# Kernel tuning notes

Hardware: AMD Instinct MI355X
Metric: run time of the kernel (lower is better)

Reference implementation:

```python
"""Two-layer hybrid decoder trunk (YOCO-style dual path).

Layer pattern (DEPTH=2): [A] short gated convolution layer, then [B] forgetting-attention layer.
Every layer: macaron pair of half-step SwiGLU FFNs around the token mixer, each sub-layer wrapped
in sandwich RMSNorm (pre-norm on the input, post-norm on the output, post-norm output added to the
residual; FFN halves added with weight 1/2).
The B layers do not project their own keys/values: one shared K, V and per-head forget-gate
cumulative log-decay are computed once from the residual stream after the last A layer
(including its second FFN) and reused by every B layer, which keeps only its own query/output-gate
and output projections.

Inputs: x (BATCH, SEQ, D_MODEL) float32 plus weights. Output: (BATCH, SEQ, D_MODEL).
"""
import math
import jax, jax.numpy as jnp
from jax import lax

D_MODEL = 1024
BATCH = 16
SEQ = 2048
DEPTH = 2

N_A = max(1, DEPTH // 2)
N_B = DEPTH - N_A
N_HEADS = 16
HEAD_DIM = D_MODEL // N_HEADS
D_FF = 2816
CONV_WIDTH = 3
Q_BLOCK = 128
RMS_EPS = 1e-6


def rms_norm(x, g):
    xf = x.astype(jnp.float32)
    y = xf * lax.rsqrt(jnp.mean(xf * xf, axis=-1, keepdims=True) + RMS_EPS)
    return (y * g.astype(jnp.float32)).astype(x.dtype)


def swiglu(x, w_in, w_out):
    gate, up = jnp.split(x @ w_in, 2, axis=-1)
    return (jax.nn.silu(gate) * up) @ w_out


def short_conv_mixer(x, w_in, conv_k, w_out):
    b_gate, c_gate, h = jnp.split(x @ w_in, 3, axis=-1)
    u = c_gate * h
    y = lax.conv_general_dilated(
        u, conv_k[:, None, :].astype(u.dtype),
        window_strides=(1,), padding=[(CONV_WIDTH - 1, 0)],
        dimension_numbers=("NWC", "WIO", "NWC"),
        feature_group_count=D_MODEL)
    return (b_gate * y) @ w_out


def shared_kv(x, kv_g, kv_w, forget_b):
    bsz, seq, _ = x.shape
    p = rms_norm(x, kv_g) @ kv_w
    k = p[..., :D_MODEL].reshape(bsz, seq, N_HEADS, HEAD_DIM).transpose(0, 2, 1, 3)
    v = p[..., D_MODEL:2 * D_MODEL].reshape(bsz, seq, N_HEADS, HEAD_DIM).transpose(0, 2, 1, 3)
    f_logit = (p[..., 2 * D_MODEL:] + forget_b).astype(jnp.float32)
    log_f = jax.nn.log_sigmoid(f_logit)
    c = jnp.cumsum(log_f, axis=1).transpose(0, 2, 1)
    return k, v, c


def forgetting_attention(x, k, v, c, w_qg, w_o):
    bsz, seq, _ = x.shape
    n_blk = seq // Q_BLOCK
    q, gate = jnp.split(x @ w_qg, 2, axis=-1)
    q = q.reshape(bsz, seq, N_HEADS, HEAD_DIM).transpose(0, 2, 1, 3)
    q_blocks = q.reshape(bsz, N_HEADS, n_blk, Q_BLOCK, HEAD_DIM).transpose(2, 0, 1, 3, 4)
    c_blocks = c.reshape(bsz, N_HEADS, n_blk, Q_BLOCK).transpose(2, 0, 1, 3)
    k_pos = jnp.arange(seq)
    scale = 1.0 / math.sqrt(HEAD_DIM)

    def attend_block(args):
        qb, cb, i = args
        s = jnp.einsum("bhqd,bhkd->bhqk", qb, k, preferred_element_type=jnp.float32) * scale
        s = s + cb[..., None] - c[:, :, None, :]
        q_pos = i * Q_BLOCK + jnp.arange(Q_BLOCK)
        s = jnp.where(k_pos[None, :] <= q_pos[:, None], s, -jnp.inf)
        p = jax.nn.softmax(s, axis=-1)
        return jnp.einsum("bhqk,bhkd->bhqd", p.astype(v.dtype), v)

    o = lax.map(attend_block, (q_blocks, c_blocks, jnp.arange(n_blk)))
    o = o.transpose(1, 0, 3, 2, 4).reshape(bsz, seq, D_MODEL)
    return (jax.nn.sigmoid(gate) * o) @ w_o


def setup_inputs(seed: int = 0) -> dict:
    key = jax.random.key(seed)
    ks = jax.random.split(key, 24)
    f32 = jnp.float32

    def w(k, shape, fan_in):
        return jax.random.normal(k, shape, f32) * fan_in ** -0.5

    def gain(k, shape):
        return 1.0 + 0.05 * jax.random.normal(k, shape, f32)

    return {
        "x": jax.random.normal(ks[0], (BATCH, SEQ, D_MODEL), f32),
        "ffn1_pre_g": gain(ks[1], (DEPTH, D_MODEL)),
        "ffn1_post_g": gain(ks[2], (DEPTH, D_MODEL)),
        "ffn1_w_in": w(ks[3], (DEPTH, D_MODEL, 2 * D_FF), D_MODEL),
        "ffn1_w_out": w(ks[4], (DEPTH, D_FF, D_MODEL), D_FF),
        "mix_pre_g": gain(ks[5], (DEPTH, D_MODEL)),
        "mix_post_g": gain(ks[6], (DEPTH, D_MODEL)),
        "ffn2_pre_g": gain(ks[7], (DEPTH, D_MODEL)),
        "ffn2_post_g": gain(ks[8], (DEPTH, D_MODEL)),
        "ffn2_w_in": w(ks[9], (DEPTH, D_MODEL, 2 * D_FF), D_MODEL),
        "ffn2_w_out": w(ks[10], (DEPTH, D_FF, D_MODEL), D_FF),
        "conv_w_in": w(ks[11], (N_A, D_MODEL, 3 * D_MODEL), D_MODEL),
        "conv_k": w(ks[12], (N_A, CONV_WIDTH, D_MODEL), CONV_WIDTH),
        "conv_w_out": w(ks[13], (N_A, D_MODEL, D_MODEL), D_MODEL),
        "kv_g": gain(ks[14], (D_MODEL,)),
        "kv_w": w(ks[15], (D_MODEL, 2 * D_MODEL + N_HEADS), D_MODEL),
        "forget_b": jax.random.uniform(ks[16], (N_HEADS,), f32, 1.0, 3.0),
        "attn_w_qg": w(ks[17], (N_B, D_MODEL, 2 * D_MODEL), D_MODEL),
        "attn_w_o": w(ks[18], (N_B, D_MODEL, D_MODEL), D_MODEL),
    }


def reference(x, ffn1_pre_g, ffn1_post_g, ffn1_w_in, ffn1_w_out, mix_pre_g, mix_post_g,
              ffn2_pre_g, ffn2_post_g, ffn2_w_in, ffn2_w_out, conv_w_in, conv_k, conv_w_out,
              kv_g, kv_w, forget_b, attn_w_qg, attn_w_o):
    k = v = c = None
    for l in range(DEPTH):
        if l == N_A:
            k, v, c = shared_kv(x, kv_g, kv_w, forget_b)
        h = swiglu(rms_norm(x, ffn1_pre_g[l]), ffn1_w_in[l], ffn1_w_out[l])
        x = x + 0.5 * rms_norm(h, ffn1_post_g[l])
        xn = rms_norm(x, mix_pre_g[l])
        if l < N_A:
            m = short_conv_mixer(xn, conv_w_in[l], conv_k[l], conv_w_out[l])
        else:
            j = l - N_A
            m = forgetting_attention(xn, k, v, c, attn_w_qg[j], attn_w_o[j])
        x = x + rms_norm(m, mix_post_g[l])
        h = swiglu(rms_norm(x, ffn2_pre_g[l]), ffn2_w_in[l], ffn2_w_out[l])
        x = x + 0.5 * rms_norm(h, ffn2_post_g[l])
    return x
```

## Files before the change

kernel.hip:

```cpp
#include <hip/hip_runtime.h>
#include <hip/hip_cooperative_groups.h>
#include <cstdio>
#include <cstdint>
namespace cg = cooperative_groups;
namespace pg8 {
#define PG8_LAS __attribute__((address_space(3)))
typedef unsigned short bf16_t;
typedef short bf16x8 __attribute__((ext_vector_type(8)));
typedef float f32x4 __attribute__((ext_vector_type(4)));
typedef unsigned u32x4 __attribute__((ext_vector_type(4)));
constexpr int BM = 256, BK = 64, HALF = 128, HTB = HALF * BK * 2  , STAGE_BYTES = 8 * HTB, NXCD = 8, WGM = 8;

__host__ __device__ __forceinline__ int lds_byte(int r, int c) { const int st = (r >> 4) * 2 + (c >> 5), rr = r & 15, cc = c & 31, ob = rr * 64 + cc * 2; return st * 1024 + (ob ^ (((ob >> 9) & 1) << 5)); }
__host__ __device__ __forceinline__ void stage_rc(int b, int& R, int& C) { const int st = b / 1024, sb = b % 1024, swz = sb ^ (((sb >> 9) & 1) << 5); R = (st >> 1) * 16 + swz / 64; C = (st & 1) * 32 + (swz % 64) / 2; }
__host__ __device__ __forceinline__ int perm32(int rho) { const int n = rho >> 4, i = rho & 15; return 8 * (i >> 2) + 4 * n + (i & 3); }

struct Unit { int pm, pn; };
struct Gemm { const bf16_t* A; const bf16_t* Bt; int M, N, K; };

struct StaticOrder {
    int nM, nN, nwg, G, c;
    __host__ __device__ void init(int M, int N, int G_, int c_) { nM = M / BM; nN = N / BM; nwg = nM * nN; G = G_; c = c_; }
    __host__ __device__ bool next(int i, Unit& u) const {
        const long L = (long)i * G + c; if (L >= nwg) return false;
// ... 314 lines not shown
  #pragma unroll
  for(int d0=0;d0<4;++d0)qr[d0]=*reinterpret_cast<const bf16x8*>(&Qw[(long)r32*DM+d0*16+hi*8]);
  float mhat=0.f,l_reg=0.f;f32x16 o[2];o[0]=f32x16{};o[1]=f32x16{};
  const int qrel=wid*QBLK+r32;
  #define CMASK(P0,P1,t) do{int jb_=(t)-(NT-4); if(jb_>=0)cmask(P0,P1,jb_,qrel,hi);}while(0)
  bool resc=false;
  #define START(P0,P1) do{ const float rm=rowmax(P0,P1); resc=false; \
    { const float dl=rm; mhat=fadd_s(mhat,dl); \
      _Pragma("unroll") for(int r=0;r<16;++r){P0[r]=fsub_s(P0[r],dl);P1[r]=fsub_s(P1[r],dl);} \
      } \
    _Pragma("unroll") for(int r=0;r<16;++r)P0[r]=__builtin_amdgcn_exp2f(P0[r]); }while(0)
  #define RESC() do{ if(resc){ asm volatile("s_waitcnt lgkmcnt(0)":::"memory"); \
      _Pragma("unroll") for(int d_=0;d_<2;++d_) _Pragma("unroll") for(int r=0;r<16;++r)o[d_][r]*=wsf[crow(r,hi)]; } }while(0)
  f32x16 pA0,pA1,pB0,pB1;
  int sl_prev=0,sl_cur=0,sl_next=SLOTB;
  #define ROT() do{sl_prev=sl_cur;sl_cur=sl_next;sl_next=(sl_next==(NSLOT-1)*SLOTB)?0:sl_next+SLOTB;}while(0)
  DMA_K(2,2*SLOTB);
  WAIT_BAR(3);
  CINIT(pA0,pA1,0);
  qkt(pA0,pA1,Kbase,qr,r32,hi);asm volatile("s_nop 15\n\ts_nop 7":"+v"(pA0),"+v"(pA1));CMASK(pA0,pA1,0);
  START(pA0,pA1);
  _Pragma("unroll") for(int r=0;r<16;++r)pA1[r]=__builtin_amdgcn_exp2f(pA1[r]);
  WAIT_BAR(0);
  DMA_K(3,0);DMA_V(1,SLOTB);
  ROT();
  kload8(kf,kp0+sl_cur);
  WAIT_BAR(2);
  s16x4 vlo[8],vhi[8]; u32x4 pw0,pw1,pw2,pw3;
  #define PKW(P,B) cvtpk_s(P[B],P[B+1])
  #define PAF(k) __builtin_bit_cast(bf16x8,pw##k)
  #define VFR(i) (bf16x8){vlo[i][0],vlo[i][1],vlo[i][2],vlo[i][3],vhi[i][0],vhi[i][1],vhi[i][2],vhi[i][3]}
  #define PIN(x) asm volatile("":"+v"(x))
  #define MX3(a,b,c) __builtin_fmaxf(__builtin_fmaxf((a),(b)),(c))
  #define GAPA(MF,A0,A1,A2,A3,W0,W1,PW) do{ MF; sacc+=A0; sacc+=A1; sacc+=A2; sacc+=A3; PIN(sacc); W0; W1; PIN(PW); SBAR(); }while(0)
  #define EX(v) __builtin_amdgcn_exp2f(v)
  #define GAPB(MF,X,B) do{ MF; X[B]=EX(X[B]); X[B+1]=EX(X[B+1]); X[B+2]=EX(X[B+2]); X[B+3]=EX(X[B+3]); PIN(X); SBAR(); }while(0)
  #define VRD(i) do{ vlo[i]=vtr(vp_+(((i)>>2)*4096+((i)&3)*1024)); vhi[i]=vtr(vp_+(((i)>>2)*4096+((i)&3)*1024+512)); }while(0)
  #define KRD(G,j) do{ if(G){ kload2(kf,kp0+sl_next,j); SBAR(); } }while(0)
  #define STEP(C0,C1,P0,P1,t,GK,GV,GL) do{ SBAR(); CINIT(C0,C1,t); SBAR(); \
    const lds_cptr vp_=vp0+sl_prev; \
    VRD(0); SBAR(); float sacc=(P0[0]+P0[1]); \
    GAPA(C0=__builtin_amdgcn_mfma_f32_32x32x16_bf16(kf[0],qr[0],C0,0,0,0), P0[2],P0[3],P0[4],P0[5],     pw0[0]=PKW(P0,0), pw0[1]=PKW(P0,2), pw0); \
    VRD(4); SBAR(); GAPA(C1=__builtin_amdgcn_mfma_f32_32x32x16_bf16(kf[1],qr[0],C1,0,0,0), P0[6],P0[7],P0[8],P0[9],     pw0[2]=PKW(P0,4), pw0[3]=PKW(P0,6), pw0); \
    VRD(1); SBAR(); GAPA(C0=__builtin_amdgcn_mfma_f32_32x32x16_bf16(kf[2],qr[1],C0,0,0,0),   P0[10],P0[11],P0[12],P0[13], pw1[0]=PKW(P0,8), pw1[1]=PKW(P0,10), pw1); \
    VRD(5); SBAR(); GAPA(C1=__builtin_amdgcn_mfma_f32_32x32x16_bf16(kf[3],qr[1],C1,0,0,0),   P0[14],P0[15],P1[0],P1[1],   pw1[2]=PKW(P0,12),pw1[3]=PKW(P0,14), pw1); \
    VRD(2); SBAR(); GAPA(C0=__builtin_amdgcn_mfma_f32_32x32x16_bf16(kf[4],qr[2],C0,0,0,0),   P1[2],P1[3],P1[4],P1[5],     pw2[0]=PKW(P1,0), pw2[1]=PKW(P1,2), pw2); \
    VRD(6); SBAR(); GAPA(C1=__builtin_amdgcn_mfma_f32_32x32x16_bf16(kf[5],qr[2],C1,0,0,0),   P1[6],P1[7],P1[8],P1[9],     pw2[2]=PKW(P1,4), pw2[3]=PKW(P1,6), pw2); \
    VRD(3); SBAR(); GAPA(C0=__builtin_amdgcn_mfma_f32_32x32x16_bf16(kf[6],qr[3],C0,0,0,0),   P1[10],P1[11],P1[12],P1[13], pw3[0]=PKW(P1,8), pw3[1]=PKW(P1,10), pw3); \
    VRD(7); SBAR(); GAPA(C1=__builtin_amdgcn_mfma_f32_32x32x16_bf16(kf[7],qr[3],C1,0,0,0),   P1[14],P1[15],0.f,0.f,       pw3[2]=PKW(P1,12),pw3[3]=PKW(P1,14), pw3); \
    l_reg+=sacc; \
    if(GK){DMA_K((t)+3,sl_cur);} if(GV){DMA_V((t)+1,sl_next);} \
    CMASK(C0,C1,t); \
    { float a=MX3(C0[0],C0[1],C1[0]),b=MX3(C0[2],C0[3],C1[1]); a=MX3(a,C1[2],C1[3]); \
      _Pragma("unroll") for(int r=4;r<16;r+=4){a=MX3(a,C0[r],C0[r+1]);b=MX3(b,C0[r+2],C0[r+3]);a=MX3(a,C1[r],C1[r+1]);b=MX3(b,C1[r+2],C1[r+3]);} \
      float rm=__builtin_fmaxf(a,b); { auto rr=__builtin_amdgcn_permlane32_swap(__float_as_uint(rm),__float_as_uint(rm),false,false); rm=__builtin_fmaxf(__uint_as_float(rr[0]),__uint_as_float(rr[1])); } \
      resc=false; \
      if(__builtin_expect(__any(rm>(float)THRL),0)){ const float dl=__builtin_fmaxf(rm,0.f); mhat+=dl; \
        _Pragma("unroll") for(int r=0;r<16;++r){C0[r]-=dl;C1[r]-=dl;} \
        const float f=__builtin_amdgcn_exp2f(-dl); l_reg*=f; if(hi==0)wsf[r32]=f; resc=true; } } \
    SBAR(); \
    GAPB(o[0]=__builtin_amdgcn_mfma_f32_32x32x16_bf16(PAF(0),VFR(0),o[0],0,0,0), C0,0); \
    GAPB(o[1]=__builtin_amdgcn_mfma_f32_32x32x16_bf16(PAF(0),VFR(4),o[1],0,0,0), C0,4); \
    KRD(GL,0); GAPB(o[0]=__builtin_amdgcn_mfma_f32_32x32x16_bf16(PAF(1),VFR(1),o[0],0,0,0), C0,8); \
    KRD(GL,1); GAPB(o[1]=__builtin_amdgcn_mfma_f32_32x32x16_bf16(PAF(1),VFR(5),o[1],0,0,0), C0,12); \
    KRD(GL,2); GAPB(o[0]=__builtin_amdgcn_mfma_f32_32x32x16_bf16(PAF(2),VFR(2),o[0],0,0,0), C1,0); \
    KRD(GL,3); GAPB(o[1]=__builtin_amdgcn_mfma_f32_32x32x16_bf16(PAF(2),VFR(6),o[1],0,0,0), C1,4); \
    GAPB(o[0]=__builtin_amdgcn_mfma_f32_32x32x16_bf16(PAF(3),VFR(3),o[0],0,0,0), C1,8); \
    GAPB(o[1]=__builtin_amdgcn_mfma_f32_32x32x16_bf16(PAF(3),VFR(7),o[1],0,0,0), C1,12); \
    }while(0)
  int t=1;
  #undef CMASK
  #define CMASK(P0,P1,t) do{}while(0)
  for(;t+5<NT;t+=2){
    STEP(pB0,pB1,pA0,pA1,t,true,true,true);     WAIT_BAR(2); RESC(); ROT();
    STEP(pA0,pA1,pB0,pB1,t+1,true,true,true);   WAIT_BAR(2); RESC(); ROT();
  }
  #undef CMASK
  #define CMASK(P0,P1,t) do{int jb_=(t)-(NT-4); if(jb_>=0)cmask(P0,P1,jb_,qrel,hi);}while(0)
  #define ENDW(tt) do{ if((tt)+3<NT){WAIT_BAR(2);} else if((tt)+2<NT){WAIT_BAR(1);} else {WAIT_BAR(0);} }while(0)
  for(;t+1<NT;t+=2){
    STEP(pB0,pB1,pA0,pA1,t,(t+3<NT),(t+1<NT),(t+1<NT));       ENDW(t);   RESC(); ROT();
    STEP(pA0,pA1,pB0,pB1,t+1,(t+4<NT),(t+2<NT),(t+2<NT));     ENDW(t+1); RESC(); ROT();
  }
  STEP(pB0,pB1,pA0,pA1,NT-1,false,false,false); RESC();
  { float sacc=pB0[0]+pB0[1]; _Pragma("unroll") for(int r=2;r<16;++r)sacc+=pB0[r]; _Pragma("unroll") for(int r=0;r<16;++r)sacc+=pB1[r]; l_reg+=sacc;
    pw0=(u32x4){PKW(pB0,0),PKW(pB0,2),PKW(pB0,4),PKW(pB0,6)};pw1=(u32x4){PKW(pB0,8),PKW(pB0,10),PKW(pB0,12),PKW(pB0,14)};pw2=(u32x4){PKW(pB1,0),PKW(pB1,2),PKW(pB1,4),PKW(pB1,6)};pw3=(u32x4){PKW(pB1,8),PKW(pB1,10),PKW(pB1,12),PKW(pB1,14)};
    SBAR(); pv(o,vb0+sl_cur,PAF(0),PAF(1),PAF(2),PAF(3)); }
  #undef PKW
  #undef PAF
  #undef VFR
  #undef PIN
  #undef MX3
  #undef GAPA
  #undef GAPB
  #undef EX
  #undef VRD
  #undef KRD
  #undef STEP
  #undef ENDW
  {auto rr=__builtin_amdgcn_permlane32_swap(__float_as_uint(l_reg),__float_as_uint(l_reg),false,false);l_reg=__uint_as_float(rr[0])+__uint_as_float(rr[1]);}
  if(hi==0)wsf[32+r32]=l_reg;asm volatile("s_waitcnt lgkmcnt(0)":::"memory");
  float rli[16];
  #pragma unroll
  for(int r=0;r<16;++r)rli[r]=__builtin_amdgcn_rcpf(wsf[32+crow(r,hi)]);
  bf16*Ow=O+(rowbase+q0+wid*QBLK)*DM+h*D;
  { bf16*stg=(bf16*)(shm+LDS_OST)+wid*2048;
    #pragma unroll
    for(int r=0;r<16;++r){const int orow=crow(r,hi);
      #pragma unroll
      for(int d0=0;d0<2;++d0)stg[orow*64+d0*32+r32]=__float2bfloat16(o[d0][r]*rli[r]);}
    asm volatile("s_waitcnt lgkmcnt(0)":::"memory");
    const bf16*Gw=GT+(rowbase+q0+wid*QBLK)*DM+h*D;
    u32x4 gv[4];
    #pragma unroll
    for(int i=0;i<4;++i){const int row=i*8+(lane>>3),ch=lane&7; gv[i]=*(const u32x4*)(Gw+(long)row*DM+ch*8);}
    #pragma unroll
    for(int i=0;i<4;++i){const int row=i*8+(lane>>3),ch=lane&7; u32x4 v=*(const u32x4*)(stg+row*64+ch*8);
      #pragma unroll
      for(int e=0;e<4;++e){ const float o0=__uint_as_float(v[e]<<16)*__uint_as_float(gv[i][e]<<16), o1=__uint_as_float(v[e]&0xffff0000u)*__uint_as_float(gv[i][e]&0xffff0000u); v[e]=cvtpk_s(o0,o1); }
      ATTN_STORE16(Ow+(long)row*DM+ch*8,v);} }
  asm volatile("s_waitcnt lgkmcnt(0)\n\ts_barrier":::"memory");
  #undef CINIT
  #undef DMA_K
  #undef DMA_V
  #undef CMASK
  #undef START
  #undef RESC
  #undef ROT
}
constexpr int ATTN_LDS_BYTES=LDS_BYTES;
struct AttnTensors { const bf16* Q; const bf16* K; const bf16* V; bf16* O; const bf16* G; const float* C2; };
struct AttnUnit { int bh; int qb; };
struct StaticOrder {
  int vcu, G;
  __device__ __forceinline__ explicit StaticOrder(int grid,int block):vcu((grid%8==0)?(block%8)*(grid/8)+block/8:block),G(grid){}
  __device__ __forceinline__ bool next(int i,AttnUnit&u)const{ const int bh=vcu+(i>>3)*G; if(bh>=BATCH*NHEAD)return false; u.bh=bh; u.qb=7-(i&7); return true; }
  __device__ __forceinline__ void a_ready(const AttnUnit&)const{}
  __device__ __forceinline__ void done(const AttnUnit&)const{}
};
template<class Sched,int THRL=8> __device__ __forceinline__ void attn_phase(char*lds,const AttnTensors&T,const Sched&S,const int tid){
  AttnUnit u;
  for(int i=0;S.next(i,u);++i){ S.a_ready(u); attn_unit<THRL>(u.bh/NHEAD,u.bh%NHEAD,u.qb,T.Q,T.K,T.V,T.O,T.G,T.C2,(i&7)==0,lds,tid); S.done(u); }
}
#undef SBAR
#undef WAIT_BAR
}
constexpr int NWAVES = 8;
constexpr int BATCH = 16, SEQ = 2048, D = 1024, NH = 16, FF = 2816, FF2 = 2 * FF;
constexpr int M = BATCH * SEQ;
constexpr int NKV = 2304;
constexpr float RMS_EPS = 1e-6f;
static_assert(attn_body::BATCH == BATCH && attn_body::SEQ == SEQ && attn_body::DM == D, "attention body geometry");
constexpr size_t MiB = 1u << 20;
constexpr size_t WS_WFI = 2 * MiB;
constexpr size_t WS_WFO = 46 * MiB;
constexpr size_t WS_WCI = 68 * MiB;
constexpr size_t WS_WCO = 74 * MiB;
constexpr size_t WS_WKV = 76 * MiB;
constexpr size_t WS_WQG = 81 * MiB;
constexpr size_t WS_WO = 85 * MiB;
constexpr size_t WS_FL = 88 * MiB;
constexpr size_t WS_C2 = 90 * MiB;
constexpr size_t WS_RS = 92 * MiB;
constexpr size_t WS_XH = 96 * MiB;
constexpr size_t WS_R = 160 * MiB;
constexpr size_t WS_K = 352 * MiB, WS_V = 416 * MiB, WS_END = 480 * MiB;
static_assert(WS_WFI + 4 * (size_t)FF2 * D * 2 <= WS_WFO && WS_WFO + 4 * (size_t)D * FF * 2 <= WS_WCI && WS_WKV + (size_t)NKV * D * 2 <= WS_WQG && WS_R + (size_t)M * FF * 2 <= WS_K, "d_ws map");
constexpr int RING_BYTES = 131072, LDS_BYTES = 147456;
static_assert(attn_body::ATTN_LDS_BYTES <= RING_BYTES && pg8::STAGE_BYTES <= RING_BYTES, "LDS map");

#define GAS __attribute__((address_space(1)))
#define LAS __attribute__((address_space(3)))
typedef unsigned short bf16;
typedef unsigned v4u __attribute__((ext_vector_type(4)));
typedef unsigned v2u __attribute__((ext_vector_type(2)));
typedef float f32x4 __attribute__((ext_vector_type(4)));
#define LDS_WAIT() asm volatile("s_waitcnt lgkmcnt(0)" ::: "memory")
__device__ __forceinline__ unsigned f2bf(float f) { unsigned u = __builtin_bit_cast(unsigned, f); return (u + 0x7fffu + ((u >> 16) & 1u)) >> 16; }
__device__ __forceinline__ unsigned pk2(float lo, float hi) { return f2bf(lo) | (f2bf(hi) << 16); }
__device__ __forceinline__ float bflo(unsigned w) { return __uint_as_float(w << 16); }
__device__ __forceinline__ float bfhi(unsigned w) { return __uint_as_float(w & 0xffff0000u); }

struct Frame { LAS unsigned char* lds; int tid, lane, wave, vcu, G; };

__device__ __forceinline__ float wave_sum(float v) {
#pragma unroll
    for (int o = 1; o < 64; o <<= 1) v += __shfl_xor(v, o);
    return v;
}
enum { MAP_PLAIN = 0, MAP_SWIGLU = 1, MAP_CONV = 2 };
__device__ __forceinline__ int map_row(int mode, int n0) {
    if (mode == MAP_SWIGLU) { const int up = n0 >= FF ? 1 : 0, j = n0 - up * FF; return 256 * (j >> 7) + 128 * up + (j & 127); }
    if (mode == MAP_CONV) { if (n0 < D) return 2 * D + n0; const int hh = n0 >= 2 * D ? 1 : 0, j = n0 - D - hh * D; return 256 * (j >> 7) + 128 * hh + (j & 127); }
    return n0;
}
__device__ __forceinline__ void cvt_item(const float* W, int ldw, int K, int ncols, const float* gain, bf16* WT, int mode, LAS float* scr, int item, int lane) {
    const int nblk = ncols / 32, kb = item / nblk, nb = item % nblk, k0 = 64 * kb, n0 = 32 * nb;
#pragma unroll 8
    for (int i = 0; i < 32; ++i) { const int kk = 2 * i + (lane >> 5); scr[kk * 33 + (lane & 31)] = W[(size_t)(k0 + kk) * ldw + n0 + (lane & 31)]; }
    const int c = lane & 7, drow = map_row(mode, n0);
    f32x4 g0 = (f32x4){1.f, 1.f, 1.f, 1.f}, g1 = g0;
    if (gain) { g0 = *(const f32x4*)(gain + k0 + 8 * c); g1 = *(const f32x4*)(gain + k0 + 8 * c + 4); }
    LDS_WAIT(); asm volatile("" ::: "memory");
#pragma unroll
    for (int j = 0; j < 4; ++j) { const int n = (lane >> 3) + 8 * j; const LAS float* s = scr + (8 * c) * 33 + n;
        v4u o; o.x = pk2(s[0 * 33] * g0[0], s[1 * 33] * g0[1]); o.y = pk2(s[2 * 33] * g0[2], s[3 * 33] * g0[3]); o.z = pk2(s[4 * 33] * g1[0], s[5 * 33] * g1[1]); o.w = pk2(s[6 * 33] * g1[2], s[7 * 33] * g1[3]);
        *(GAS v4u*)(WT + (size_t)(drow + n) * K + k0 + 8 * c) = o; }
    LDS_WAIT(); asm volatile("" ::: "memory");
}
struct Ptrs {
    const float *x, *ffn1_pre_g, *ffn1_post_g, *ffn1_w_in, *ffn1_w_out, *mix_pre_g, *mix_post_g, *ffn2_pre_g, *ffn2_post_g, *ffn2_w_in, *ffn2_w_out,
                *conv_w_in, *conv_k, *conv_w_out, *kv_g, *kv_w, *forget_b, *attn_w_qg, *attn_w_o;
};
__device__ __forceinline__ void convert_weights(const Frame& F, const Ptrs& P, unsigned char* ws) {
    LAS float* scr = (LAS float*)(F.lds + F.wave * 16384);
    const int gw = F.vcu * NWAVES + F.wave, NGW = F.G * NWAVES;
    constexpr int I_FI = (D / 64) * (FF2 / 32), I_FO = (FF / 64) * (D / 32), I_CI = (D / 64) * (3 * D / 32), I_DD = (D / 64) * (D / 32), I_2D = (D / 64) * (2 * D / 32);
    constexpr int NITEMS = 4 * I_FI + 4 * I_FO + I_CI + I_DD + I_2D + I_2D + I_DD;
    for (int it = gw; it < NITEMS; it += NGW) {
        int r = it;
        if (r < 4 * I_FI) { const int i = r / I_FI, l = i >> 1, w2 = i & 1; r -= i * I_FI;
            cvt_item((w2 ? P.ffn2_w_in : P.ffn1_w_in) + (size_t)l * D * FF2, FF2, D, FF2, (w2 ? P.ffn2_pre_g : P.ffn1_pre_g) + l * D, (bf16*)(ws + WS_WFI) + (size_t)i * FF2 * D, MAP_SWIGLU, scr, r, F.lane); continue; }
        r -= 4 * I_FI;
        if (r < 4 * I_FO) { const int i = r / I_FO, l = i >> 1, w2 = i & 1; r -= i * I_FO;
            cvt_item((w2 ? P.ffn2_w_out : P.ffn1_w_out) + (size_t)l * FF * D, D, FF, D, nullptr, (bf16*)(ws + WS_WFO) + (size_t)i * D * FF, MAP_PLAIN, scr, r, F.lane); continue; }
        r -= 4 * I_FO;
        if (r < I_CI) { cvt_item(P.conv_w_in, 3 * D, D, 3 * D, P.mix_pre_g, (bf16*)(ws + WS_WCI), MAP_CONV, scr, r, F.lane); continue; } r -= I_CI;
        if (r < I_DD) { cvt_item(P.conv_w_out, D, D, D, nullptr, (bf16*)(ws + WS_WCO), MAP_PLAIN, scr, r, F.lane); continue; } r -= I_DD;
        if (r < I_2D) { cvt_item(P.kv_w, 2 * D + NH, D, 2 * D, P.kv_g, (bf16*)(ws + WS_WKV), MAP_PLAIN, scr, r, F.lane); continue; } r -= I_2D;
        if (r < I_2D) { cvt_item(P.attn_w_qg, 2 * D, D, 2 * D, P.mix_pre_g + D, (bf16*)(ws + WS_WQG), MAP_PLAIN, scr, r, F.lane); continue; } r -= I_2D;
        cvt_item(P.attn_w_o, D, D, D, nullptr, (bf16*)(ws + WS_WO), MAP_PLAIN, scr, r, F.lane);
    }
    bf16* wkv = (bf16*)(ws + WS_WKV);
    const int gt = F.vcu * (NWAVES * 64) + F.tid, NGT = F.G * NWAVES * 64;
    for (int e = gt; e < NH * D; e += NGT) { const int n = e / D, k = e % D; wkv[(size_t)(2 * D + n) * D + k] = (bf16)f2bf(P.kv_w[(size_t)k * (2 * D + NH) + 2 * D + n] * P.kv_g[k]); }
    unsigned* wz = (unsigned*)(wkv + (size_t)(2 * D + NH) * D);
    for (int e = gt; e < (NKV - 2 * D - NH) * D / 2; e += NGT) wz[e] = 0u;
}
__device__ __forceinline__ void thin_phase(const Frame& F, const float* xin, bf16* X, const bf16* hb, const float* gpost, float w, float* rs, float* outf, int flags) {
    constexpr int R = 4;
    const int gw = F.vcu * NWAVES + F.wave, NGW = F.G * NWAVES, lane = F.lane;
    const bool has_h = flags & 1, src32 = flags & 2, fin = flags & 4;
    f32x4 gp[4];
#pragma unroll
    for (int j = 0; j < 4; ++j) gp[j] = has_h ? *(const GAS f32x4*)(gpost + 4 * lane + 256 * j) * w : (f32x4){0.f, 0.f, 0.f, 0.f};
    for (long base = (long)gw * R; base < M; base += (long)NGW * R) {
        f32x4 xv[R][4]; v2u hv[R][4];
        if (src32) {
#pragma unroll
            for (int r = 0; r < R; ++r)
#pragma unroll
                for (int j = 0; j < 4; ++j) xv[r][j] = *(const GAS f32x4*)(xin + (size_t)(base + r) * D + 4 * lane + 256 * j);
        } else {
#pragma unroll
            for (int r = 0; r < R; ++r)
#pragma unroll
                for (int j = 0; j < 4; ++j) { const v2u t = *(const GAS v2u*)(X + (size_t)(base + r) * D + 4 * lane + 256 * j); xv[r][j] = (f32x4){bflo(t.x), bfhi(t.x), bflo(t.y), bfhi(t.y)}; }
        }
        if (has_h) {
#pragma unroll
            for (int r = 0; r < R; ++r)
#pragma unroll
                for (int j = 0; j < 4; ++j) hv[r][j] = *(const GAS v2u*)(hb + (size_t)(base + r) * D + 4 * lane + 256 * j);
        }
#pragma unroll
        for (int r = 0; r < R; ++r) {
            if (has_h) {
                f32x4 h[4]; float ss = 0.f;
#pragma unroll
                for (int j = 0; j < 4; ++j) { h[j] = (f32x4){bflo(hv[r][j].x), bfhi(hv[r][j].x), bflo(hv[r][j].y), bfhi(hv[r][j].y)}; ss += (h[j].x * h[j].x + h[j].y * h[j].y) + (h[j].z * h[j].z + h[j].w * h[j].w); }
                const float rh = 1.0f / sqrtf(wave_sum(ss) * (1.0f / D) + RMS_EPS);
#pragma unroll
                for (int j = 0; j < 4; ++j) xv[r][j] += h[j] * rh * gp[j];
            }
            if (fin) {
#pragma unroll
                for (int j = 0; j < 4; ++j) *(GAS f32x4*)(outf + (size_t)(base + r) * D + 4 * lane + 256 * j) = xv[r][j];
            } else {
                float s2 = 0.f;
#pragma unroll
                for (int j = 0; j < 4; ++j) s2 += (xv[r][j].x * xv[r][j].x + xv[r][j].y * xv[r][j].y) + (xv[r][j].z * xv[r][j].z + xv[r][j].w * xv[r][j].w);
                const float r2 = 1.0f / sqrtf(wave_sum(s2) * (1.0f / D) + RMS_EPS);
                if (lane == 0) rs[base + r] = r2;
#pragma unroll
                for (int j = 0; j < 4; ++j) { v2u o; o.x = pk2(xv[r][j].x, xv[r][j].y); o.y = pk2(xv[r][j].z, xv[r][j].w); *(GAS v2u*)(X + (size_t)(base + r) * D + 4 * lane + 256 * j) = o; }
            }
        }
    }
}
__device__ __forceinline__ void conv_phase(const Frame& F, const bf16* U, const bf16* Bg, const float* ck, bf16* Z) {
    constexpr int RB = 16;
    const int gw = F.vcu * NWAVES + F.wave, NGW = F.G * NWAVES, lane = F.lane;
    for (int it = gw; it < (M / RB) * 2; it += NGW) {
        const int r0 = (it >> 1) * RB, c0 = (it & 1) * 512 + lane * 8;
        float kw[3][8];
#pragma unroll
        for (int wq = 0; wq < 3; ++wq) { const f32x4 a = *(const f32x4*)(ck + wq * D + c0), b = *(const f32x4*)(ck + wq * D + c0 + 4);
            kw[wq][0] = a.x; kw[wq][1] = a.y; kw[wq][2] = a.z; kw[wq][3] = a.w; kw[wq][4] = b.x; kw[wq][5] = b.y; kw[wq][6] = b.z; kw[wq][7] = b.w; }
        const bool first = (r0 % SEQ) == 0;
        v4u u2 = (v4u){0u, 0u, 0u, 0u}, u1 = u2;
        if (!first) { u2 = *(const GAS v4u*)(U + (size_t)(r0 - 2) * D + c0); u1 = *(const GAS v4u*)(U + (size_t)(r0 - 1) * D + c0); }
#pragma unroll 4
        for (int r = 0; r < RB; ++r) {
            const v4u u0 = *(const GAS v4u*)(U + (size_t)(r0 + r) * D + c0), bg = *(const GAS v4u*)(Bg + (size_t)(r0 + r) * D + c0);
            v4u o;
#pragma unroll
            for (int e = 0; e < 4; ++e) {
                const float ylo = kw[0][2 * e] * bflo(u2[e]) + kw[1][2 * e] * bflo(u1[e]) + kw[2][2 * e] * bflo(u0[e]);
                const float yhi = kw[0][2 * e + 1] * bfhi(u2[e]) + kw[1][2 * e + 1] * bfhi(u1[e]) + kw[2][2 * e + 1] * bfhi(u0[e]);
                o[e] = pk2(ylo * bflo(bg[e]), yhi * bfhi(bg[e]));
            }
            *(GAS v4u*)(Z + (size_t)(r0 + r) * D + c0) = o;
            u2 = u1; u1 = u0;
        }
    }
}
__device__ __forceinline__ void cumsum_phase(const Frame& F, const float* FL, const float* fb, float* C2) {
    if (F.wave != 0) return;
    for (int bh = F.vcu; bh < BATCH * NH; bh += F.G) {
        const int b = bh / NH, h = bh % NH; const float bias = fb[h]; float carry = 0.f;
        for (int j = 0; j < SEQ / 64; ++j) {
            const int t = 64 * j + F.lane; const float xl = FL[((size_t)b * SEQ + t) * NH + h] + bias;
            float v = fminf(xl, 0.f) - log1pf(expf(-fabsf(xl)));
#pragma unroll
            for (int o = 1; o < 64; o <<= 1) { const float y = __shfl_up(v, o); if (F.lane >= o) v += y; }
            v += carry; C2[(size_t)bh * SEQ + t] = v * 1.4426950408889634f; carry = __shfl(v, 63);
        }
    }
}

struct Args { const float* in[19]; float* out; unsigned char* ws; };
__global__ void __launch_bounds__(NWAVES * 64, 2) yoco_fwd(Args args) {
    extern __shared__ __attribute__((aligned(16))) unsigned char lds[];
    cg::grid_group grid = cg::this_grid();
    Frame F;
    F.lds = (LAS unsigned char*)lds; F.tid = threadIdx.x; F.lane = F.tid & 63; F.wave = __builtin_amdgcn_readfirstlane(F.tid >> 6);
    F.G = gridDim.x; { const int bx = blockIdx.x; F.vcu = (F.G % 8 == 0) ? (bx % 8) * (F.G / 8) + bx / 8 : bx; }
    Ptrs P;
    P.x = args.in[0]; P.ffn1_pre_g = args.in[1]; P.ffn1_post_g = args.in[2]; P.ffn1_w_in = args.in[3]; P.ffn1_w_out = args.in[4]; P.mix_pre_g = args.in[5]; P.mix_post_g = args.in[6];
    P.ffn2_pre_g = args.in[7]; P.ffn2_post_g = args.in[8]; P.ffn2_w_in = args.in[9]; P.ffn2_w_out = args.in[10]; P.conv_w_in = args.in[11]; P.conv_k = args.in[12]; P.conv_w_out = args.in[13];
    P.kv_g = args.in[14]; P.kv_w = args.in[15]; P.forget_b = args.in[16]; P.attn_w_qg = args.in[17]; P.attn_w_o = args.in[18];
    float* out = args.out; unsigned char* ws = args.ws;
    bf16* const XH = (bf16*)(ws + WS_XH); bf16* const RH = (bf16*)(ws + WS_R);
    bf16* const Ub = RH; bf16* const Bgb = RH + (size_t)M * D; bf16* const Zb = RH + 2 * (size_t)M * D;
    bf16* const Qb = RH; bf16* const Gtb = RH + (size_t)M * D;
    bf16* const Kb = (bf16*)(ws + WS_K); bf16* const Vb = (bf16*)(ws + WS_V);
    bf16* const WFI = (bf16*)(ws + WS_WFI); bf16* const WFO = (bf16*)(ws + WS_WFO);
    float* const FL = (float*)(ws + WS_FL); float* const C2 = (float*)(ws + WS_C2); float* const RS = (float*)(ws + WS_RS);
    bf16* const HS = (bf16*)out;

    enum { K_GEMM = 0, K_THIN = 1, K_CONV = 2, K_ATT = 3 };
    constexpr int NPH = 21;
    struct PhaseDesc { unsigned long long p0, p1, p2, p3; int kind, mode, N, K, ldc, flags; float w; int sync; };
    LAS unsigned* const tabw = (LAS unsigned*)(F.lds + RING_BYTES + 1024);
#define TAB_PUT(i, d) do { LAS unsigned* t_ = tabw + 16 * (i); t_[0] = (unsigned)(d).p0; t_[1] = (unsigned)((d).p0 >> 32); t_[2] = (unsigned)(d).p1; t_[3] = (unsigned)((d).p1 >> 32); t_[4] = (unsigned)(d).p2; t_[5] = (unsigned)((d).p2 >> 32); \
        t_[6] = (unsigned)(d).p3; t_[7] = (unsigned)((d).p3 >> 32); t_[8] = (unsigned)(d).kind; t_[9] = (unsigned)(d).mode; t_[10] = (unsigned)(d).N; t_[11] = (unsigned)(d).K; t_[12] = (unsigned)(d).ldc; t_[13] = (unsigned)(d).flags; \
        t_[14] = __float_as_uint((d).w); t_[15] = (unsigned)(d).sync; } while (0)
    if (F.tid == 0) {
#define PD_GEMM(i, A_, B_, N_, K_, mode_, O0_, O1_, ldc_, sync_) do { PhaseDesc d; d.p0 = (unsigned long long)(A_); d.p1 = (unsigned long long)(B_); d.p2 = (unsigned long long)(O0_); d.p3 = (unsigned long long)(O1_); \
        d.kind = K_GEMM; d.mode = (mode_); d.N = (N_); d.K = (K_); d.ldc = (ldc_); d.flags = 0; d.w = 0.f; d.sync = (sync_); TAB_PUT(i, d); } while (0)
#define PD_THIN(i, hs_, g_, w_, flags_, cums_, sync_) do { PhaseDesc d; d.p0 = (unsigned long long)(hs_); d.p1 = (unsigned long long)(g_); d.p2 = 0; d.p3 = 0; \
        d.kind = K_THIN; d.mode = (cums_); d.N = 0; d.K = 0; d.ldc = 0; d.flags = (flags_); d.w = (w_); d.sync = (sync_); TAB_PUT(i, d); } while (0)
#define PD_OTHER(i, kind_) do { PhaseDesc d; d.p0 = 0; d.p1 = 0; d.p2 = 0; d.p3 = 0; d.kind = (kind_); d.mode = 0; d.N = 0; d.K = 0; d.ldc = 0; d.flags = 0; d.w = 0.f; d.sync = 1; TAB_PUT(i, d); } while (0)
#define PD_UP(i, j)   PD_GEMM(i, XH, WFI + (size_t)(j) * FF2 * D, FF2, D, pg8::EM_SWIGLU, RH, 0, FF, 1)
#define PD_DOWN(i, j, hs) PD_GEMM(i, RH, WFO + (size_t)(j) * D * FF, D, FF, pg8::EM_PLAIN, hs, 0, D, 1)
        PD_UP(0, 0); PD_DOWN(1, 0, HS);
        PD_THIN(2, HS, P.ffn1_post_g, 0.5f, 1, 0, 1);
        PD_GEMM(3, XH, ws + WS_WCI, 3 * D, D, pg8::EM_CONV, Ub, Bgb, D, 1);
        PD_OTHER(4, K_CONV);
        PD_GEMM(5, Zb, ws + WS_WCO, D, D, pg8::EM_PLAIN, HS, 0, D, 1);
        PD_THIN(6, HS, P.mix_post_g, 1.0f, 1, 0, 1);
        PD_UP(7, 1); PD_DOWN(8, 1, HS);
        PD_THIN(9, HS, P.ffn2_post_g, 0.5f, 1, 0, 1);
        PD_GEMM(10, XH, ws + WS_WKV, NKV, D, pg8::EM_KV, Kb, Vb, D, 0);
        PD_UP(11, 2); PD_DOWN(12, 2, HS);
        PD_THIN(13, HS, P.ffn1_post_g + D, 0.5f, 1, 1, 1);
        PD_GEMM(14, XH, ws + WS_WQG, 2 * D, D, pg8::EM_QG, Qb, Gtb, D, 1);
        PD_OTHER(15, K_ATT);
        PD_GEMM(16, Qb, ws + WS_WO, D, D, pg8::EM_PLAIN, HS, 0, D, 1);
        PD_THIN(17, HS, P.mix_post_g + D, 1.0f, 1, 0, 1);
        PD_UP(18, 3); PD_DOWN(19, 3, Kb);
        PD_THIN(20, Kb, P.ffn2_post_g + D, 0.5f, 5, 0, 0);
#undef PD_GEMM
#undef PD_THIN
#undef PD_OTHER
#undef PD_UP
#undef PD_DOWN
    }
    convert_weights(F, P, ws);
    thin_phase(F, P.x, XH, nullptr, nullptr, 0.f, RS, nullptr, 2);
    const float* const conv_k = P.conv_k; const float* const forget_b = P.forget_b;
    grid.sync();
#define RFL(v) __builtin_amdgcn_readfirstlane((int)(v))
#define RFL64(v) (((unsigned long long)(unsigned)RFL((v) >> 32) << 32) | (unsigned long long)(unsigned)RFL((v) & 0xffffffffull))
    const int wave0 = F.wave, bx0 = (int)blockIdx.x, vcu0 = F.vcu;
    for (int ph = 0; ph < NPH; ++ph) {
        int tid, bx = bx0, vcu = vcu0; asm volatile("v_mbcnt_lo_u32_b32 %0, -1, 0\n\tv_mbcnt_hi_u32_b32 %0, -1, %0" : "=v"(tid)); asm volatile("" : "+s"(bx), "+s"(vcu));
        tid += wave0 * 64;
        F.tid = tid; F.lane = tid & 63; F.wave = __builtin_amdgcn_readfirstlane(tid >> 6); F.vcu = vcu;
        const LAS unsigned* const td = tabw + 16 * ph;
#define TD32(k) RFL(td[k])
#define TD64(k) (((unsigned long long)(unsigned)TD32((k) + 1) << 32) | (unsigned long long)(unsigned)TD32(k))
        const int kind = TD32(8);
        if (kind == K_GEMM) {
            pg8::Gemm g{(const bf16*)TD64(0), (const bf16*)TD64(2), M, TD32(10), TD32(11)};
            pg8::EpiMulti E{TD32(9), (pg8::EpiMulti::gbf)TD64(4), (pg8::EpiMulti::gbf)TD64(6), (pg8::EpiMulti::gf32)FL, TD32(12), attn_body::C2, (const GAS float*)RS};
            pg8::StaticOrder S; S.init(g.M, g.N, F.G, bx);
            pg8::gemm_phase<pg8::EpiMulti, pg8::StaticOrder, true, true>(F.lds, g, S, E, tid);
        } else if (kind == K_THIN) {
            if (TD32(9)) cumsum_phase(F, FL, forget_b, C2);
            thin_phase(F, nullptr, XH, (const bf16*)TD64(0), (const float*)TD64(2), __uint_as_float((unsigned)TD32(14)), RS, out, TD32(13));
        } else if (kind == K_CONV) {
            conv_phase(F, Ub, Bgb, conv_k, Zb);
        } else {
            const attn_body::AttnTensors AT{(const attn_body::bf16*)Qb, (const attn_body::bf16*)Kb, (const attn_body::bf16*)Vb, (attn_body::bf16*)Qb, (const attn_body::bf16*)Gtb, C2};
            const attn_body::StaticOrder S((int)F.G, bx);
            attn_body::attn_phase<attn_body::StaticOrder>((char*)lds, AT, S, tid);
        }
        asm volatile("" ::: "memory");
        if (TD32(15)) grid.sync();
    }
#undef TD32
#undef TD64
#undef RFL
#undef RFL64
}

extern "C" void kernel_launch(void* const* d_in, const int* in_sizes, int n_in, void* d_out, int out_size, void* d_ws, size_t ws_size, hipStream_t stream) {
    static int grid = 0;
    if (grid == 0) {
        if (n_in != 19 || in_sizes[0] != M * D || out_size != M * D || ws_size < WS_END) { fprintf(stderr, "kernel_launch: unexpected shapes (n_in %d, in0 %d, out %d, ws %zu); nothing launched\n", n_in, n_in > 0 ? in_sizes[0] : -1, out_size, ws_size); grid = -1; return; }
        int dev = 0, cus = 0, per_cu = 0;
        if (hipGetDevice(&dev) != hipSuccess || hipDeviceGetAttribute(&cus, hipDeviceAttributeMultiprocessorCount, dev) != hipSuccess) { fprintf(stderr, "kernel_launch: device query failed\n"); grid = -1; return; }
        if (hipFuncSetAttribute((const void*)yoco_fwd, hipFuncAttributeMaxDynamicSharedMemorySize, LDS_BYTES) != hipSuccess) { fprintf(stderr, "kernel_launch: hipFuncSetAttribute failed\n"); grid = -1; return; }
        if (hipOccupancyMaxActiveBlocksPerMultiprocessor(&per_cu, (const void*)yoco_fwd, NWAVES * 64, LDS_BYTES) != hipSuccess || per_cu < 1) { fprintf(stderr, "kernel_launch: occupancy query says %d blocks per CU\n", per_cu); per_cu = 1; }
        (void)hipGetLastError();
        grid = cus * per_cu;
    }
    if (grid < 0) return;
    Args a{};
    for (int i = 0; i < 19; ++i) a.in[i] = (const float*)d_in[i];
    a.out = (float*)d_out; a.ws = (unsigned char*)d_ws;
    void* kargs[] = {&a};
    const hipError_t e = hipLaunchCooperativeKernel((const void*)yoco_fwd, dim3(grid), dim3(NWAVES * 64), kargs, LDS_BYTES, stream);
    if (e != hipSuccess) fprintf(stderr, "kernel_launch: cooperative launch failed: %s (grid %d)\n", hipGetErrorString(e), grid);
}
```

Before: 3.639 ms.

## Replace per-phase grid.sync with hierarchical XCD-aware atomic barrier

Swaps the cooperative-groups grid.sync between the 21 fused phases for a custom two-level barrier. Blocks first count arrivals per XCD, then one leader per XCD joins a top-level counter, using relaxed agent-scope atomics with explicit fences and s_sleep spinning. The control words are zeroed with a memset before each launch. Attention output now goes to a separate buffer instead of overwriting Q in place. PROBE macros (default 0) are added for timing experiments; the spin timeout bailout could silently break synchronisation if it ever fires.

```diff
diff --git a/kernel.hip b/kernel.hip
--- a/kernel.hip
+++ b/kernel.hip
@@ -490,6 +490,8 @@
 constexpr float RMS_EPS = 1e-6f;
 static_assert(attn_body::BATCH == BATCH && attn_body::SEQ == SEQ && attn_body::DM == D, "attention body geometry");
 constexpr size_t MiB = 1u << 20;
+constexpr size_t WS_CTL = 0, CTL_ZERO_BYTES = 65536;
+constexpr int CW_BAR = 4096;
 constexpr size_t WS_WFI = 2 * MiB;
 constexpr size_t WS_WFO = 46 * MiB;
 constexpr size_t WS_WCI = 68 * MiB;
@@ -526,6 +528,74 @@
     for (int o = 1; o < 64; o <<= 1) v += __shfl_xor(v, o);
     return v;
 }
+#define XB_TMO      128
+#define XB_XCNT(j)  (256  + 64 * (j))
+#define XB_XSUB(j)  (1280 + 64 * (j))
+#define XB_XGEN(j)  (2304 + 64 * (j))
+#define XB_TOP      3328
+#define XB_TOPGEN   3392
+#define XCD_BAR_WORDS 3456
+#define XB_SPIN_CAP (1u << 18)
+
+__device__ __forceinline__ unsigned xb_ld(unsigned* p)              { return __hip_atomic_load(p, __ATOMIC_RELAXED, __HIP_MEMORY_SCOPE_AGENT); }
+__device__ __forceinline__ unsigned xb_add(unsigned* p, unsigned v) { return __hip_atomic_fetch_add(p, v, __ATOMIC_RELAXED, __HIP_MEMORY_SCOPE_AGENT); }
+__device__ __forceinline__ unsigned xb_xcc_id() { return (unsigned)__builtin_amdgcn_s_getreg((3 << 11) | 20) & 0xFu; }
+#define XB_SPIN(cond, bar) do { unsigned _sp = 0; while (cond) { __builtin_amdgcn_s_sleep(1); \
+    if ((++_sp & 255u) == 0u) { if (xb_ld(&(bar)[XB_TMO])) break; if (_sp > XB_SPIN_CAP) { atomicAdd(&(bar)[XB_TMO], 1u); break; } } } } while (0)
+
+struct XcdBarrier {
+    unsigned* bar; unsigned x;
+    volatile LAS unsigned* st;
+};
+
+__device__ __forceinline__ XcdBarrier xcd_barrier_post(unsigned* bar, volatile LAS unsigned* st) {
+    XcdBarrier b; b.bar = bar; b.x = xb_xcc_id(); b.st = st;
+    if (threadIdx.x == 0) (void)xb_add(&bar[XB_XCNT(b.x)], 1u);
+    return b;
+}
+__device__ __forceinline__ void xcd_barrier_complete(unsigned* bar, unsigned x, unsigned& nloc, unsigned& nx) {
+    const unsigned G = gridDim.x * gridDim.y * gridDim.z;
+    unsigned sum, cnt, mine, sp = 0u;
+    for (;;) {
+        sum = 0u; cnt = 0u; mine = 0u;
+#pragma unroll
+        for (unsigned j = 0; j < 16; ++j) { const unsigned c = xb_ld(&bar[XB_XCNT(j)]); sum += c; cnt += (c > 0u) ? 1u : 0u; mine = (j == x) ? c : mine; }
+        if (sum == G) break;
+        __builtin_amdgcn_s_sleep(1);
+        if ((++sp & 255u) == 0u) { if (xb_ld(&bar[XB_TMO])) break; if (sp > XB_SPIN_CAP) { atomicAdd(&bar[XB_TMO], 1u); break; } }
+    }
+    nloc = mine > 0u ? mine : 1u; nx = cnt > 0u ? cnt : 1u;
+}
+
+__device__ __forceinline__ void xcd_barrier(const XcdBarrier& b) {
+    asm volatile("s_waitcnt vmcnt(0)" ::: "memory");
+    __syncthreads();
+    if (threadIdx.x == 0) {
+        unsigned* bar = b.bar;
+        __builtin_amdgcn_s_waitcnt(0);
+        unsigned nloc = b.st[0], nx = b.st[1];
+        if (nloc == 0u) { xcd_barrier_complete(bar, b.x, nloc, nx); b.st[0] = nloc; b.st[1] = nx; }
+        const unsigned old = xb_add(&bar[XB_XSUB(b.x)], 1u);
+        const unsigned gen = old / nloc;
+        if (old + 1u == (gen + 1u) * nloc) {
+            __builtin_amdgcn_fence(__ATOMIC_RELEASE, "agent");
+            asm volatile("s_waitcnt vmcnt(0)" ::: "memory");
+            const unsigned og = xb_add(&bar[XB_TOP], 1u);
+            const unsigned tg = og / nx;
+            if (og + 1u == (tg + 1u) * nx) xb_add(&bar[XB_TOPGEN], 1u);
+            else XB_SPIN(xb_ld(&bar[XB_TOPGEN]) == tg, bar);
+            __builtin_amdgcn_fence(__ATOMIC_ACQUIRE, "agent");
+            xb_add(&bar[XB_XGEN(b.x)], 1u);
+            asm volatile("s_waitcnt vmcnt(0)" ::: "memory");
+        } else {
+            XB_SPIN(xb_ld(&bar[XB_XGEN(b.x)]) == gen, bar);
+            __builtin_amdgcn_fence(__ATOMIC_ACQUIRE, "agent");
+            asm volatile("s_waitcnt vmcnt(0)" ::: "memory");
+        }
+    }
+    __syncthreads();
+}
+
 enum { MAP_PLAIN = 0, MAP_SWIGLU = 1, MAP_CONV = 2 };
 __device__ __forceinline__ int map_row(int mode, int n0) {
     if (mode == MAP_SWIGLU) { const int up = n0 >= FF ? 1 : 0, j = n0 - up * FF; return 256 * (j >> 7) + 128 * up + (j & 127); }
@@ -667,6 +737,9 @@
     }
 }
 
+#ifndef PROBE
+#define PROBE 0
+#endif
 struct Args { const float* in[19]; float* out; unsigned char* ws; };
 __global__ void __launch_bounds__(NWAVES * 64, 2) yoco_fwd(Args args) {
     extern __shared__ __attribute__((aligned(16))) unsigned char lds[];
@@ -674,6 +747,10 @@
     Frame F;
     F.lds = (LAS unsigned char*)lds; F.tid = threadIdx.x; F.lane = F.tid & 63; F.wave = __builtin_amdgcn_readfirstlane(F.tid >> 6);
     F.G = gridDim.x; { const int bx = blockIdx.x; F.vcu = (F.G % 8 == 0) ? (bx % 8) * (F.G / 8) + bx / 8 : bx; }
+    volatile LAS unsigned* const MISC = (volatile LAS unsigned*)(F.lds + RING_BYTES + 512);
+    if (F.tid < 32) MISC[F.tid] = 0u;
+    __syncthreads();
+    const XcdBarrier xbar = xcd_barrier_post((unsigned*)(args.ws + WS_CTL) + CW_BAR, MISC + 8);
     Ptrs P;
     P.x = args.in[0]; P.ffn1_pre_g = args.in[1]; P.ffn1_post_g = args.in[2]; P.ffn1_w_in = args.in[3]; P.ffn1_w_out = args.in[4]; P.mix_pre_g = args.in[5]; P.mix_post_g = args.in[6];
     P.ffn2_pre_g = args.in[7]; P.ffn2_post_g = args.in[8]; P.ffn2_w_in = args.in[9]; P.ffn2_w_out = args.in[10]; P.conv_w_in = args.in[11]; P.conv_k = args.in[12]; P.conv_w_out = args.in[13];
@@ -681,25 +758,25 @@
     float* out = args.out; unsigned char* ws = args.ws;
     bf16* const XH = (bf16*)(ws + WS_XH); bf16* const RH = (bf16*)(ws + WS_R);
     bf16* const Ub = RH; bf16* const Bgb = RH + (size_t)M * D; bf16* const Zb = RH + 2 * (size_t)M * D;
-    bf16* const Qb = RH; bf16* const Gtb = RH + (size_t)M * D;
+    bf16* const Qb = RH; bf16* const Gtb = RH + (size_t)M * D; bf16* const Ob = RH + 2 * (size_t)M * D;
     bf16* const Kb = (bf16*)(ws + WS_K); bf16* const Vb = (bf16*)(ws + WS_V);
     bf16* const WFI = (bf16*)(ws + WS_WFI); bf16* const WFO = (bf16*)(ws + WS_WFO);
     float* const FL = (float*)(ws + WS_FL); float* const C2 = (float*)(ws + WS_C2); float* const RS = (float*)(ws + WS_RS);
     bf16* const HS = (bf16*)out;
 
     enum { K_GEMM = 0, K_THIN = 1, K_CONV = 2, K_ATT = 3 };
-    constexpr int NPH = 21;
     struct PhaseDesc { unsigned long long p0, p1, p2, p3; int kind, mode, N, K, ldc, flags; float w; int sync; };
     LAS unsigned* const tabw = (LAS unsigned*)(F.lds + RING_BYTES + 1024);
 #define TAB_PUT(i, d) do { LAS unsigned* t_ = tabw + 16 * (i); t_[0] = (unsigned)(d).p0; t_[1] = (unsigned)((d).p0 >> 32); t_[2] = (unsigned)(d).p1; t_[3] = (unsigned)((d).p1 >> 32); t_[4] = (unsigned)(d).p2; t_[5] = (unsigned)((d).p2 >> 32); \
         t_[6] = (unsigned)(d).p3; t_[7] = (unsigned)((d).p3 >> 32); t_[8] = (unsigned)(d).kind; t_[9] = (unsigned)(d).mode; t_[10] = (unsigned)(d).N; t_[11] = (unsigned)(d).K; t_[12] = (unsigned)(d).ldc; t_[13] = (unsigned)(d).flags; \
         t_[14] = __float_as_uint((d).w); t_[15] = (unsigned)(d).sync; } while (0)
     if (F.tid == 0) {
+        int n_ = 0;
 #define PD_GEMM(i, A_, B_, N_, K_, mode_, O0_, O1_, ldc_, sync_) do { PhaseDesc d; d.p0 = (unsigned long long)(A_); d.p1 = (unsigned long long)(B_); d.p2 = (unsigned long long)(O0_); d.p3 = (unsigned long long)(O1_); \
-        d.kind = K_GEMM; d.mode = (mode_); d.N = (N_); d.K = (K_); d.ldc = (ldc_); d.flags = 0; d.w = 0.f; d.sync = (sync_); TAB_PUT(i, d); } while (0)
+        d.kind = K_GEMM; d.mode = (mode_); d.N = (N_); d.K = (K_); d.ldc = (ldc_); d.flags = 0; d.w = 0.f; d.sync = (sync_); TAB_PUT(n_, d); ++n_; if (PROBE == 1) { d.sync = 1; TAB_PUT(n_, d); ++n_; } } while (0)
 #define PD_THIN(i, hs_, g_, w_, flags_, cums_, sync_) do { PhaseDesc d; d.p0 = (unsigned long long)(hs_); d.p1 = (unsigned long long)(g_); d.p2 = 0; d.p3 = 0; \
-        d.kind = K_THIN; d.mode = (cums_); d.N = 0; d.K = 0; d.ldc = 0; d.flags = (flags_); d.w = (w_); d.sync = (sync_); TAB_PUT(i, d); } while (0)
-#define PD_OTHER(i, kind_) do { PhaseDesc d; d.p0 = 0; d.p1 = 0; d.p2 = 0; d.p3 = 0; d.kind = (kind_); d.mode = 0; d.N = 0; d.K = 0; d.ldc = 0; d.flags = 0; d.w = 0.f; d.sync = 1; TAB_PUT(i, d); } while (0)
+        d.kind = K_THIN; d.mode = (cums_); d.N = 0; d.K = 0; d.ldc = 0; d.flags = (flags_); d.w = (w_); d.sync = (sync_); TAB_PUT(n_, d); ++n_; } while (0)
+#define PD_OTHER(i, kind_) do { PhaseDesc d; d.p0 = 0; d.p1 = 0; d.p2 = 0; d.p3 = 0; d.kind = (kind_); d.mode = 0; d.N = 0; d.K = 0; d.ldc = 0; d.flags = 0; d.w = 0.f; d.sync = 1; TAB_PUT(n_, d); ++n_; if (PROBE == 2 && (kind_) == K_ATT) { TAB_PUT(n_, d); ++n_; } } while (0)
 #define PD_UP(i, j)   PD_GEMM(i, XH, WFI + (size_t)(j) * FF2 * D, FF2, D, pg8::EM_SWIGLU, RH, 0, FF, 1)
 #define PD_DOWN(i, j, hs) PD_GEMM(i, RH, WFO + (size_t)(j) * D * FF, D, FF, pg8::EM_PLAIN, hs, 0, D, 1)
         PD_UP(0, 0); PD_DOWN(1, 0, HS);
@@ -715,10 +792,11 @@
         PD_THIN(13, HS, P.ffn1_post_g + D, 0.5f, 1, 1, 1);
         PD_GEMM(14, XH, ws + WS_WQG, 2 * D, D, pg8::EM_QG, Qb, Gtb, D, 1);
         PD_OTHER(15, K_ATT);
-        PD_GEMM(16, Qb, ws + WS_WO, D, D, pg8::EM_PLAIN, HS, 0, D, 1);
+        PD_GEMM(16, Ob, ws + WS_WO, D, D, pg8::EM_PLAIN, HS, 0, D, 1);
         PD_THIN(17, HS, P.mix_post_g + D, 1.0f, 1, 0, 1);
         PD_UP(18, 3); PD_DOWN(19, 3, Kb);
         PD_THIN(20, Kb, P.ffn2_post_g + D, 0.5f, 5, 0, 0);
+        tabw[16 * 63] = (unsigned)n_;
 #undef PD_GEMM
 #undef PD_THIN
 #undef PD_OTHER
@@ -726,12 +804,16 @@
 #undef PD_DOWN
     }
     convert_weights(F, P, ws);
+#if PROBE == 3
+    convert_weights(F, P, ws);
+#endif
     thin_phase(F, P.x, XH, nullptr, nullptr, 0.f, RS, nullptr, 2);
     const float* const conv_k = P.conv_k; const float* const forget_b = P.forget_b;
     grid.sync();
 #define RFL(v) __builtin_amdgcn_readfirstlane((int)(v))
 #define RFL64(v) (((unsigned long long)(unsigned)RFL((v) >> 32) << 32) | (unsigned long long)(unsigned)RFL((v) & 0xffffffffull))
     const int wave0 = F.wave, bx0 = (int)blockIdx.x, vcu0 = F.vcu;
+    const int NPH = RFL(tabw[16 * 63]);
     for (int ph = 0; ph < NPH; ++ph) {
         int tid, bx = bx0, vcu = vcu0; asm volatile("v_mbcnt_lo_u32_b32 %0, -1, 0\n\tv_mbcnt_hi_u32_b32 %0, -1, %0" : "=v"(tid)); asm volatile("" : "+s"(bx), "+s"(vcu));
         tid += wave0 * 64;
@@ -751,12 +833,15 @@
         } else if (kind == K_CONV) {
             conv_phase(F, Ub, Bgb, conv_k, Zb);
         } else {
-            const attn_body::AttnTensors AT{(const attn_body::bf16*)Qb, (const attn_body::bf16*)Kb, (const attn_body::bf16*)Vb, (attn_body::bf16*)Qb, (const attn_body::bf16*)Gtb, C2};
+            const attn_body::AttnTensors AT{(const attn_body::bf16*)Qb, (const attn_body::bf16*)Kb, (const attn_body::bf16*)Vb, (attn_body::bf16*)Ob, (const attn_body::bf16*)Gtb, C2};
             const attn_body::StaticOrder S((int)F.G, bx);
             attn_body::attn_phase<attn_body::StaticOrder>((char*)lds, AT, S, tid);
         }
         asm volatile("" ::: "memory");
-        if (TD32(15)) grid.sync();
+        if (TD32(15)) xcd_barrier(xbar);
+#if PROBE == 4
+        if (TD32(15)) xcd_barrier(xbar);
+#endif
     }
 #undef TD32
 #undef TD64
@@ -776,6 +861,7 @@
         grid = cus * per_cu;
     }
     if (grid < 0) return;
+    if (hipMemsetAsync((char*)d_ws + WS_CTL, 0, CTL_ZERO_BYTES, stream) != hipSuccess) { fprintf(stderr, "kernel_launch: hipMemsetAsync of the control words failed; nothing launched\n"); return; }
     Args a{};
     for (int i = 0; i < 19; ++i) a.in[i] = (const float*)d_in[i];
     a.out = (float*)d_out; a.ws = (unsigned char*)d_ws;
```

New measurement: 3.294 ms. 9.5% less time.
